# Performance work log

Measured on AMD Instinct MI355X. Metric: run time of the kernel, lower is better.

The kernel has to match this reference:

```python
"""Hybrid decoder trunk: DEPTH layers, each with sandwich-normalised parallel token mixers followed by a sandwich-normalised SwiGLU FFN.

Three token mixers read the same RMS-normalised input through one combined input projection:
  A) multi-head latent attention (low-rank q / kv latents, decoupled shared rotary key),
  B) short gated depthwise convolution y = B * conv3(C * x_in),
  C) forgetting attention (softmax logits plus cumulative log forget-gate bias).
Each branch is projected to D_MODEL, the branches are merged with per-channel sigmoid gates
computed from the input, then one output projection. 16 learned meta tokens are prepended
before layer 0 and removed at the end.

Inputs : x (BATCH, SEQ, D_MODEL) float32 plus per-layer parameters (leading DEPTH axis).
Output : (BATCH, SEQ, D_MODEL).
"""
import jax, jax.numpy as jnp
from jax import lax
import numpy as np

D_MODEL = 2048
BATCH = 4
SEQ = 2048
DEPTH = 4

N_META = 16
BLOCK = 128
EPS = 1e-6
NEG_INF = -1e30
ROPE_THETA = 10000.0
MLA_HEADS = 8
MLA_Q_RANK = 512
MLA_KV_RANK = 512
MLA_NOPE = 128
MLA_ROPE = 64
MLA_V = 128
CONV_WIDTH = 1024
CONV_K = 3
FOX_HEADS = 8
FOX_HEAD_DIM = 128
FORGET_BIAS_MEAN = 2.0
N_BRANCH = 3
BRANCH_WIDTH = 1024
D_FF = -(-8 * D_MODEL // (3 * 256)) * 256
FOX_WIDTH = FOX_HEADS * FOX_HEAD_DIM
IN_SPLITS = (MLA_Q_RANK, MLA_KV_RANK, MLA_ROPE,
             CONV_WIDTH, CONV_WIDTH, CONV_WIDTH,
             FOX_WIDTH, FOX_WIDTH, FOX_WIDTH, FOX_HEADS,
             N_BRANCH * D_MODEL)
D_IN = sum(IN_SPLITS)


def _split_points():
    return [int(v) for v in np.cumsum(IN_SPLITS)[:-1]]


def rms_norm(x, g):
    xf = x.astype(jnp.float32)
    y = xf * lax.rsqrt(jnp.mean(xf * xf, axis=-1, keepdims=True) + EPS) * g.astype(jnp.float32)
    return y.astype(x.dtype)


def rope_tables(length):
    inv_freq = 1.0 / (ROPE_THETA ** (jnp.arange(0, MLA_ROPE, 2, dtype=jnp.float32) / MLA_ROPE))
    ang = jnp.arange(length, dtype=jnp.float32)[:, None] * inv_freq[None, :]
    return jnp.cos(ang)[:, None, :], jnp.sin(ang)[:, None, :]


def apply_rope(x, cos, sin):
    xf = x.astype(jnp.float32)
    x1, x2 = xf[..., : MLA_ROPE // 2], xf[..., MLA_ROPE // 2:]
    return jnp.concatenate([x1 * cos - x2 * sin, x1 * sin + x2 * cos], axis=-1).astype(x.dtype)


def to_heads(t, n_heads):
    b, l, _ = t.shape
    return t.reshape(b, l, n_heads, -1).transpose(0, 2, 1, 3)


def blocked_causal_attention(q, k, v, scale, decay=None):
    """Causal softmax attention swept over 128-query blocks.
    q, k: (B, H, L, dk); v: (B, H, L, dv); decay: optional (B, H, L) float32 cumulative
    log forget gates c, adding c[t] - c[s] to logit[t, s].
    The sequence is front-padded so real tokens start on a block boundary and the
    meta tokens form a leading partial block; padded keys are masked."""
    b, h, l, _ = q.shape
    pad = (-l) % BLOCK
    padw = ((0, 0), (0, 0), (pad, 0), (0, 0))
    qp, kp, vp = jnp.pad(q, padw), jnp.pad(k, padw), jnp.pad(v, padw)
    lp = l + pad
    nb = lp // BLOCK
    kpos = jnp.arange(lp)
    key_ok = kpos >= pad
    q_blocks = qp.reshape(b, h, nb, BLOCK, -1).transpose(2, 0, 1, 3, 4)
    dp = None if decay is None else jnp.pad(decay, ((0, 0), (0, 0), (pad, 0)))

    def attend(qi, i, di):
        s = jnp.einsum('bhqd,bhkd->bhqk', qi, kp, preferred_element_type=jnp.float32) * scale
        if di is not None:
            s = s + (di[..., :, None] - dp[:, :, None, :])
        qpos = i * BLOCK + jnp.arange(BLOCK)
        mask = (kpos[None, :] <= qpos[:, None]) & key_ok[None, :]
        p = jax.nn.softmax(jnp.where(mask, s, NEG_INF), axis=-1).astype(vp.dtype)
        return jnp.einsum('bhqk,bhkd->bhqd', p, vp)

    idx = jnp.arange(nb)
    if decay is None:
        out = lax.map(lambda a: attend(a[0], a[1], None), (q_blocks, idx))
    else:
        d_blocks = dp.reshape(b, h, nb, BLOCK).transpose(2, 0, 1, 3)
        out = lax.map(lambda a: attend(a[0], a[1], a[2]), (q_blocks, idx, d_blocks))
    out = out.transpose(1, 2, 0, 3, 4).reshape(b, h, lp, -1)
    return out[:, :, pad:]


def hybrid_mixer(h, w_in, b_forget, g_q_lat, g_kv_lat, w_uq, w_ukv, conv_w, w_branch, w_out, cos, sin):
    b, l, _ = h.shape
    proj = h @ w_in
    (c_q, c_kv, k_pe, conv_b, conv_c, conv_x,
     f_q, f_k, f_v, f_logit, gate_logit) = jnp.split(proj, _split_points(), axis=-1)

    q = (rms_norm(c_q, g_q_lat) @ w_uq).reshape(b, l, MLA_HEADS, MLA_NOPE + MLA_ROPE)
    q_nope, q_pe = q[..., :MLA_NOPE], apply_rope(q[..., MLA_NOPE:], cos, sin)
    kv = (rms_norm(c_kv, g_kv_lat) @ w_ukv).reshape(b, l, MLA_HEADS, MLA_NOPE + MLA_V)
    k_nope, v_a = kv[..., :MLA_NOPE], kv[..., MLA_NOPE:]
    k_pe = apply_rope(k_pe[:, :, None, :], cos, sin)
    q_a = jnp.concatenate([q_nope, q_pe], axis=-1)
    k_a = jnp.concatenate([k_nope, jnp.broadcast_to(k_pe, (b, l, MLA_HEADS, MLA_ROPE))], axis=-1)
    o_a = blocked_causal_attention(q_a.transpose(0, 2, 1, 3), k_a.transpose(0, 2, 1, 3),
                                   v_a.transpose(0, 2, 1, 3), (MLA_NOPE + MLA_ROPE) ** -0.5)
    o_a = o_a.transpose(0, 2, 1, 3).reshape(b, l, MLA_HEADS * MLA_V)

    u = conv_c * conv_x
    u = lax.conv_general_dilated(u, conv_w[:, None, :].astype(u.dtype), window_strides=(1,),
                                 padding=[(CONV_K - 1, 0)], dimension_numbers=('NWC', 'WIO', 'NWC'),
                                 feature_group_count=CONV_WIDTH)
    o_b = conv_b * u

    log_f = jax.nn.log_sigmoid(f_logit.astype(jnp.float32) + b_forget.astype(jnp.float32))
    c = jnp.cumsum(log_f, axis=1).transpose(0, 2, 1)
    o_c = blocked_causal_attention(to_heads(f_q, FOX_HEADS), to_heads(f_k, FOX_HEADS),
                                   to_heads(f_v, FOX_HEADS), FOX_HEAD_DIM ** -0.5, decay=c)
    o_c = o_c.transpose(0, 2, 1, 3).reshape(b, l, FOX_WIDTH)

    o = jnp.stack([o_a, o_b, o_c], axis=2)
    y = jnp.einsum('blnw,nwd->blnd', o, w_branch)
    gates = jax.nn.sigmoid(gate_logit.astype(jnp.float32)).astype(h.dtype).reshape(b, l, N_BRANCH, D_MODEL)
    merged = jnp.sum(gates * y, axis=2)
    return merged @ w_out


def swiglu(h, w_ffn_in, w_ffn_out):
    g, u = jnp.split(h @ w_ffn_in, 2, axis=-1)
    return (jax.nn.silu(g) * u) @ w_ffn_out


def setup_inputs(seed: int = 0) -> dict:
    key = jax.random.key(seed)
    ks = jax.random.split(key, 18)
    f32 = jnp.float32

    def dense(k, shape, fan_in):
        return jax.random.normal(k, shape, f32) * fan_in ** -0.5

    def gain(k, shape):
        return 1.0 + 0.05 * jax.random.normal(k, shape, f32)

    return {
        "x": jax.random.normal(ks[0], (BATCH, SEQ, D_MODEL), f32),
        "meta": jax.random.normal(ks[1], (N_META, D_MODEL), f32),
        "w_in": dense(ks[2], (DEPTH, D_MODEL, D_IN), D_MODEL),
        "b_forget": FORGET_BIAS_MEAN + 0.1 * jax.random.normal(ks[3], (DEPTH, FOX_HEADS), f32),
        "g_q_lat": gain(ks[4], (DEPTH, MLA_Q_RANK)),
        "g_kv_lat": gain(ks[5], (DEPTH, MLA_KV_RANK)),
        "w_uq": dense(ks[6], (DEPTH, MLA_Q_RANK, MLA_HEADS * (MLA_NOPE + MLA_ROPE)), MLA_Q_RANK),
        "w_ukv": dense(ks[7], (DEPTH, MLA_KV_RANK, MLA_HEADS * (MLA_NOPE + MLA_V)), MLA_KV_RANK),
        "conv_w": dense(ks[8], (DEPTH, CONV_K, CONV_WIDTH), CONV_K),
        "w_branch": dense(ks[9], (DEPTH, N_BRANCH, BRANCH_WIDTH, D_MODEL), BRANCH_WIDTH),
        "w_out": dense(ks[10], (DEPTH, D_MODEL, D_MODEL), D_MODEL),
        "w_ffn_in": dense(ks[11], (DEPTH, D_MODEL, 2 * D_FF), D_MODEL),
        "w_ffn_out": dense(ks[12], (DEPTH, D_FF, D_MODEL), D_FF),
        "g_mix_pre": gain(ks[13], (DEPTH, D_MODEL)),
        "g_mix_post": gain(ks[14], (DEPTH, D_MODEL)),
        "g_ffn_pre": gain(ks[15], (DEPTH, D_MODEL)),
        "g_ffn_post": gain(ks[16], (DEPTH, D_MODEL)),
    }


def reference(x, meta, w_in, b_forget, g_q_lat, g_kv_lat, w_uq, w_ukv, conv_w, w_branch, w_out,
              w_ffn_in, w_ffn_out, g_mix_pre, g_mix_post, g_ffn_pre, g_ffn_post):
    b, s, _ = x.shape
    length = N_META + s
    h = jnp.concatenate([jnp.broadcast_to(meta[None].astype(x.dtype), (b, N_META, D_MODEL)), x], axis=1)
    cos, sin = rope_tables(length)
    for layer in range(DEPTH):
        hn = rms_norm(h, g_mix_pre[layer])
        mix = hybrid_mixer(hn, w_in[layer], b_forget[layer], g_q_lat[layer], g_kv_lat[layer],
                           w_uq[layer], w_ukv[layer], conv_w[layer], w_branch[layer], w_out[layer], cos, sin)
        h = h + rms_norm(mix, g_mix_post[layer])
        hn = rms_norm(h, g_ffn_pre[layer])
        h = h + rms_norm(swiglu(hn, w_ffn_in[layer], w_ffn_out[layer]), g_ffn_post[layer])
    return h[:, N_META:]
```

## Files before the change

kernel.hip:

```cpp
#include <hip/hip_runtime.h>
#include <cstdio>
#include <cstdint>

#ifndef MK_ONE_LAUNCH
#define MK_ONE_LAUNCH 1
#endif
#ifndef FAST_GEMM
#define FAST_GEMM 1
#endif
#ifndef FAST_ATTN
#define FAST_ATTN 1
#endif

#define GAS __attribute__((address_space(1)))
#define LAS __attribute__((address_space(3)))
typedef unsigned short bf16_t;
typedef short bf16x8 __attribute__((ext_vector_type(8)));
typedef float f32x4 __attribute__((ext_vector_type(4)));
typedef float f32x2 __attribute__((ext_vector_type(2)));
typedef unsigned u32x4 __attribute__((ext_vector_type(4)));
typedef unsigned u32x2 __attribute__((ext_vector_type(2)));
typedef __bf16 bf16x2_t __attribute__((ext_vector_type(2)));

constexpr int DM = 2048, NBATCH = 4, SEQ = 2048, DEPTH = 4, NMETA = 16, LSEQ = SEQ + NMETA;
// ... 122 lines not shown
__device__ __forceinline__ void tile_decode(int L, int nM, int nN, int& pm, int& pn) {
    const int nwg = nM * nN; int wgid = L;
    { const int q = nwg / 8, r = nwg % 8, xcd = wgid % 8, off = wgid / 8; wgid = (xcd < r ? xcd * (q + 1) : r * (q + 1) + (xcd - r) * q) + off; }
    const int nig = 8 * nN, gid = wgid / nig, fm = gid * 8, gsz = (nM - fm) < 8 ? (nM - fm) : 8;
    pm = fm + ((wgid % nig) % gsz); pn = (wgid % nig) / gsz;
}
struct SchedPlain {
    const char* A; const char* B; int lda, ldb, nN, G, c;
    __device__ __forceinline__ bool next(int i, Unit& u) const {
        const int L = i * G + c; if (L >= NPM * nN) return false;
        tile_decode(L, NPM, nN, u.pm, u.pn); u.tag = 0;
        u.A = A + (size_t)u.pm * 256 * lda * 2; u.B = B + (size_t)u.pn * 256 * ldb * 2; return true;
    }
};
struct SchedG2 {
    const char* Akv; const char* Bkv; const char* Aq; const char* Bq; int G, c;
    __device__ __forceinline__ bool next(int i, Unit& u) const {
        int L = i * G + c; if (L >= NPM * 14) return false;
        if (L < NPM * 8) { tile_decode(L, NPM, 8, u.pm, u.pn); u.tag = 0; u.A = Akv + (size_t)u.pm * 256 * 1024; u.B = Bkv + (size_t)u.pn * 256 * 1024; }
        else { L -= NPM * 8; tile_decode(L, NPM, 6, u.pm, u.pn); u.tag = 1; u.A = Aq + (size_t)u.pm * 256 * 1024; u.B = Bq + (size_t)u.pn * 256 * 1024; }
        return true;
    }
};
struct SchedG3 {
    const char* A; const char* B; int G, c;
    __device__ __forceinline__ bool next(int i, Unit& u) const {
        const int br = i % 3, L = (i / 3) * G + c; if (L >= NPM * 8) return false;
        tile_decode(L, NPM, 8, u.pm, u.pn); u.tag = br;
        u.A = A + ((size_t)u.pm * 256 * 3072 + br * 1024) * 2; u.B = B + ((size_t)u.pn * 256 * 3072 + br * 1024) * 2; return true;
    }
};

__device__ __forceinline__ void st_bf4(bf16_t* p, f32x4 v) { u32x2 w; w.x = cvtpk(v[0], v[1]); w.y = cvtpk(v[2], v[3]); *(u32x2*)p = w; }
struct EpiG1 {
    static constexpr bool CHAIN = false;
    bf16_t* proj; float* misc; const float* rstd;
    __device__ __forceinline__ void operator()(int, int row, int pn, int cj, f32x4& lo, f32x4& hi) const {
        const float rs = rstd[row]; lo = lo * rs; hi = hi * rs;
        if (pn >= PC_GATE / 256) {
#pragma unroll
            for (int e = 0; e < 4; ++e) { lo[e] = fmaxf(sigmoidf_(lo[e]), 7.888609052210118e-31f); hi[e] = fmaxf(sigmoidf_(hi[e]), 7.888609052210118e-31f); }
        }
        bf16_t* p = proj + (size_t)row * N1 + pn * 256 + cj;
        st_bf4(p, lo); st_bf4(p + 128, hi);
        if (pn == PC_MISC / 256) *(f32x4*)(misc + (size_t)row * 128 + cj) = lo;
    }
};
struct EpiG2 {
    static constexpr bool CHAIN = false;
    bf16_t* qa; bf16_t* ka; bf16_t* va; const float* rope;
    __device__ __forceinline__ void qcols(int row, int col, f32x4 v) const {
        const int h = col / HQK, j = col - h * HQK;
        if (j >= 128) {
            const int i0 = (j - 128) >> 1; const float* rp = rope + ((size_t)t_of(row) * 32 + i0) * 2;
            const f32x4 cs = *(const f32x4*)rp;
            v = (f32x4){v[0] * cs[0] - v[1] * cs[1], v[0] * cs[1] + v[1] * cs[0], v[2] * cs[2] - v[3] * cs[3], v[2] * cs[3] + v[3] * cs[2]};
        }
        st_bf4(qa + (size_t)row * 1536 + col, v);
    }
    __device__ __forceinline__ void operator()(int tag, int row, int pn, int cj, f32x4& lo, f32x4& hi) const {
        if (tag == 0) { st_bf4(ka + (size_t)row * 1536 + pn * HQK + cj, lo); st_bf4(va + (size_t)row * 1024 + pn * 128 + cj, hi); }
        else { qcols(row, pn * 256 + cj, lo); qcols(row, pn * 256 + 128 + cj, hi); }
    }
};
struct EpiG3 {
    static constexpr bool CHAIN = true;
    const bf16_t* proj; bf16_t* merged;
    __device__ __forceinline__ void one(int tag, int row, int col, f32x4& v) const {
        const bf16_t* gp = proj + (size_t)row * N1 + PC_GATE + tag * DM + col;
        const u32x2 g = *(const u32x2*)gp;
        f32x4 f = {bflo(g.x), bfhi(g.x), bflo(g.y), bfhi(g.y)};
        if (tag < 2) { const u32x2 gn = *(const u32x2*)(gp + DM);
            f = (f32x4){f[0] * __builtin_amdgcn_rcpf(bflo(gn.x)), f[1] * __builtin_amdgcn_rcpf(bfhi(gn.x)), f[2] * __builtin_amdgcn_rcpf(bflo(gn.y)), f[3] * __builtin_amdgcn_rcpf(bfhi(gn.y))}; }
        v = v * f;
        if (tag == 2) st_bf4(merged + (size_t)row * DM + col, v);
    }
    __device__ __forceinline__ void operator()(int tag, int row, int pn, int cj, f32x4& lo, f32x4& hi) const { one(tag, row, pn * 256 + cj, lo); one(tag, row, pn * 256 + 128 + cj, hi); }
};
struct EpiF32 {
    static constexpr bool CHAIN = false;
    float* out;
    __device__ __forceinline__ void operator()(int, int row, int pn, int cj, f32x4& lo, f32x4& hi) const {
        float* p = out + (size_t)row * DM + pn * 256 + cj; *(f32x4*)p = lo; *(f32x4*)(p + 128) = hi;
    }
};
struct EpiG5 {
    static constexpr bool CHAIN = false;
    bf16_t* act; const float* rstd;
    __device__ __forceinline__ void operator()(int, int row, int pn, int cj, f32x4& lo, f32x4& hi) const {
        const float rs = rstd[row]; lo = lo * rs; hi = hi * rs;
        f32x4 v;
#pragma unroll
        for (int e = 0; e < 4; ++e) v[e] = lo[e] * sigmoidf_(lo[e]) * hi[e];
        st_bf4(act + (size_t)row * DFF + pn * 128 + cj, v);
    }
};

template <class EF, class Sched>
__device__ __forceinline__ void gemm_simple(int K, int lda, int ldb, const Sched& S, const EF& E) {
    const int tid = threadIdx.x, wid = tid >> 6, lane = tid & 63, wr = wid >> 2, q = wid & 3, fr = lane & 15, fq = lane >> 4;
    Unit u;
#pragma unroll 1
    for (int i = 0; S.next(i, u); ++i) {
        const bf16_t* Ab = (const bf16_t*)u.A; const bf16_t* Bb = (const bf16_t*)u.B;
#pragma unroll 1
        for (int rb = 0; rb < 8; ++rb) {
            const int rloc = wr * 128 + rb * 16 + fr;
            f32x4 acc[4] = {};
            static_assert(!EF::CHAIN, "gemm_simple: no chained epilogues");
            const bf16_t* ap = Ab + (size_t)rloc * lda + fq * 8;
            const bf16_t* bp[4];
#pragma unroll
            for (int n = 0; n < 4; ++n) bp[n] = Bb + (size_t)((n >> 1) * 128 + q * 32 + (n & 1) * 16 + fr) * ldb + fq * 8;
#pragma unroll 2
            for (int k = 0; k < K; k += 32) {
                const bf16x8 a = *(const bf16x8*)(ap + k);
#pragma unroll
                for (int n = 0; n < 4; ++n) { const bf16x8 b = *(const bf16x8*)(bp[n] + k); acc[n] = __builtin_amdgcn_mfma_f32_16x16x32_bf16(b, a, acc[n], 0, 0, 0); }
            }
            const int row = u.pm * 256 + rloc;
#pragma unroll
            for (int n = 0; n < 2; ++n) E(u.tag, row, u.pn, q * 32 + n * 16 + 4 * fq, acc[n], acc[2 + n]);
        }
    }
}

namespace pg8 {
constexpr int BK = 64, HALF = 128, HTB = HALF * BK * 2, STAGE_BYTES = 8 * HTB;
__device__ __forceinline__ int lds_byte(int r, int c) { const int st = (r >> 4) * 2 + (c >> 5), rr = r & 15, cc = c & 31, ob = rr * 64 + cc * 2; return st * 1024 + (ob ^ (((ob >> 9) & 1) << 5)); }
__device__ __forceinline__ void stage_rc(int b, int& R, int& C) { const int st = b / 1024, sb = b % 1024, swz = sb ^ (((sb >> 9) & 1) << 5); R = (st >> 1) * 16 + swz / 64; C = (st & 1) * 32 + (swz % 64) / 2; }

template <class EF, class Sched, bool ALIGN_EPI>
__device__ __forceinline__ void gemm_phase(LAS unsigned char* lds, const int K, const int lda, const int ldb, const Sched& S, const EF& E) {
    int tid = threadIdx.x; asm volatile("" : "+v"(tid));
    const int wid = __builtin_amdgcn_readfirstlane(tid >> 6), lane = tid & 63, wr = wid >> 2, wc = wid & 3, fr = lane & 15, fq = lane >> 4;
    const int nt = K / BK;
    unsigned voffA[2], voffB[2];
#pragma unroll
    for (int i = 0; i < 2; ++i) { int R, C; stage_rc(tid * 16 + i * 8192, R, C); voffA[i] = (unsigned)(R * lda + C) * 2u; voffB[i] = (unsigned)(R * ldb + C) * 2u; }
    const size_t kstep = (size_t)(BK * 2);
    const size_t hstepA = (size_t)HALF * lda * 2, hstepB = (size_t)HALF * ldb * 2;
    const unsigned ldsw = (unsigned)wid * 1024u;
    const int aoff = lds_byte(wr * 64 + fr, fq * 8), boff = lds_byte(wc * 32 + fr, fq * 8);
#define PG8_SA(b, h) (((b) * 2 + (h)) * HTB)
#define PG8_SB(b, h) ((4 + (b) * 2 + (h)) * HTB)
#define PG8_STAGE(bufoff, gbase, voff) do { _Pragma("unroll") for (int _i = 0; _i < 2; ++_i) \
        __builtin_amdgcn_global_load_lds((const unsigned*)((const char*)(gbase) + (voff)[_i]), (LAS unsigned*)(lds + (bufoff) + ldsw + _i * 8192), 16, 0, 0); } while (0)
#define PG8_LDA(dst, b, h) do { _Pragma("unroll") for (int m = 0; m < 4; ++m) _Pragma("unroll") for (int k = 0; k < 2; ++k) dst[m][k] = *(const LAS bf16x8*)(lds + PG8_SA(b, h) + aoff + m * 2048 + k * 1024); } while (0)
#define PG8_LDB(dst, b, h) do { _Pragma("unroll") for (int n = 0; n < 2; ++n) _Pragma("unroll") for (int k = 0; k < 2; ++k) dst[n][k] = *(const LAS bf16x8*)(lds + PG8_SB(b, h) + boff + n * 2048 + k * 1024); } while (0)
#define PG8_MMA(ai, bj, At, Bt) do { __builtin_amdgcn_s_setprio(1); _Pragma("unroll") for (int m = 0; m < 4; ++m) _Pragma("unroll") for (int n = 0; n < 2; ++n) _Pragma("unroll") for (int k = 0; k < 2; ++k) \
        acc[ai][bj][m][n] = __builtin_amdgcn_mfma_f32_16x16x32_bf16(Bt[n][k], At[m][k], acc[ai][bj][m][n], 0, 0, 0); __builtin_amdgcn_s_setprio(0); } while (0)
#define PG8_WAIT_V(n) asm volatile("s_waitcnt vmcnt(" #n ")" ::: "memory")
#define PG8_WAIT_L(n) asm volatile("s_waitcnt lgkmcnt(" #n ")" ::: "memory")
#define PG8_BAR __builtin_amdgcn_s_barrier()
#define PG8_SCHED __builtin_amdgcn_sched_barrier(0)
    Unit cur, nxt; int ui = 0;
    if (!S.next(0, cur)) return;
    f32x4 acc[2][2][4][2];
#pragma unroll
    for (int a = 0; a < 2; ++a)
#pragma unroll
        for (int b = 0; b < 2; ++b)
#pragma unroll
            for (int m = 0; m < 4; ++m)
#pragma unroll
                for (int n = 0; n < 2; ++n) acc[a][b][m][n] = (f32x4){0.f, 0.f, 0.f, 0.f};
    bf16x8 At[4][2], B0[2][2], B1[2][2];
    const char* cA = cur.A; const char* cB = cur.B;
    PG8_STAGE(PG8_SB(0, 0), cB, voffB); PG8_STAGE(PG8_SB(0, 1), cB + hstepB, voffB); PG8_STAGE(PG8_SA(0, 0), cA, voffA); PG8_STAGE(PG8_SA(0, 1), cA + hstepA, voffA);
    if (wr == 1) PG8_BAR;
    PG8_WAIT_V(2); PG8_BAR;
    PG8_STAGE(PG8_SB(1, 0), cB + kstep, voffB); PG8_STAGE(PG8_SA(1, 0), cA + kstep, voffA); PG8_STAGE(PG8_SB(1, 1), cB + hstepB + kstep, voffB);
    PG8_WAIT_V(6); PG8_BAR;
    for (;;) {
        const bool has_next = S.next(ui + 1, nxt);
        const char* nA = has_next ? nxt.A : cA; const char* nB = has_next ? nxt.B : cB;
        for (int t = 0; t < nt; t += 2) {
            const bool last = (t == nt - 2);
            const char* a1 = cA + (size_t)(t + 1) * kstep;
            const char* a2 = last ? nA : cA + (size_t)(t + 2) * kstep; const char* b2 = last ? nB : cB + (size_t)(t + 2) * kstep;
            const char* a3 = a2 + kstep; const char* b3 = b2 + kstep;
            PG8_LDB(B0, 0, 0); PG8_LDB(B1, 0, 1); PG8_SCHED; PG8_LDA(At, 0, 0); PG8_STAGE(PG8_SA(1, 1), a1 + hstepA, voffA);
            PG8_WAIT_V(8); PG8_WAIT_L(0); PG8_BAR; PG8_MMA(0, 0, At, B0); PG8_MMA(0, 1, At, B1); PG8_BAR; PG8_SCHED;
            PG8_LDA(At, 0, 1); PG8_STAGE(PG8_SB(0, 0), b2, voffB); PG8_STAGE(PG8_SB(0, 1), b2 + hstepB, voffB); PG8_STAGE(PG8_SA(0, 0), a2, voffA);
            PG8_WAIT_V(8); PG8_WAIT_L(0); PG8_BAR; PG8_MMA(1, 0, At, B0); PG8_MMA(1, 1, At, B1); PG8_BAR; PG8_SCHED;
            PG8_LDB(B0, 1, 0); PG8_LDB(B1, 1, 1); PG8_SCHED; PG8_LDA(At, 1, 0); PG8_STAGE(PG8_SA(0, 1), a2 + hstepA, voffA);
            PG8_WAIT_V(8); PG8_WAIT_L(0); PG8_BAR; PG8_MMA(0, 0, At, B0); PG8_MMA(0, 1, At, B1); PG8_BAR; PG8_SCHED;
            PG8_LDA(At, 1, 1); PG8_STAGE(PG8_SB(1, 0), b3, voffB); PG8_STAGE(PG8_SB(1, 1), b3 + hstepB, voffB); PG8_STAGE(PG8_SA(1, 0), a3, voffA);
            PG8_WAIT_V(8); PG8_WAIT_L(0); PG8_BAR; PG8_MMA(1, 0, At, B0); PG8_MMA(1, 1, At, B1); PG8_BAR; PG8_SCHED;
        }
        if constexpr (ALIGN_EPI) { if (wr == 0) PG8_BAR; }
        {
#pragma unroll
            for (int ai = 0; ai < 2; ++ai)
#pragma unroll
                for (int m = 0; m < 4; ++m) { const int row = cur.pm * 256 + ai * HALF + wr * 64 + m * 16 + fr;
#pragma unroll
                    for (int n = 0; n < 2; ++n) E(cur.tag, row, cur.pn, wc * 32 + n * 16 + 4 * fq, acc[ai][0][m][n], acc[ai][1][m][n]); }
        }
        if (!has_next) break;
        if (!EF::CHAIN || cur.tag == 2) {
#pragma unroll
        for (int a = 0; a < 2; ++a)
#pragma unroll
            for (int b = 0; b < 2; ++b)
#pragma unroll
                for (int m = 0; m < 4; ++m)
#pragma unroll
                    for (int n = 0; n < 2; ++n) acc[a][b][m][n] = (f32x4){0.f, 0.f, 0.f, 0.f};
        }
        cur = nxt; cA = nA; cB = nB; ++ui;
        if constexpr (ALIGN_EPI) { if (wr == 1) PG8_BAR; }
    }
    PG8_WAIT_V(0);
    if constexpr (!ALIGN_EPI) { if (wr == 0) PG8_BAR; }
    PG8_BAR;
#undef PG8_SA
#undef PG8_SB
#undef PG8_STAGE
#undef PG8_LDA
#undef PG8_LDB
#undef PG8_MMA
#undef PG8_WAIT_V
#undef PG8_WAIT_L
#undef PG8_BAR
#undef PG8_SCHED
}
}

template <class EF, class Sched>
__device__ __forceinline__ void run_gemm(LAS unsigned char* lds, int K, int lda, int ldb, const Sched& S, const EF& E) {
#if FAST_GEMM
    pg8::gemm_phase<EF, Sched, true>(lds, K, lda, ldb, S, E);
#else
    gemm_simple<EF, Sched>(K, lda, ldb, S, E);
#endif
}

template <class EF>
__device__ __forceinline__ void skinny_gemm(LAS unsigned char* lds, const bf16_t* A, int lda, const bf16_t* Bt, int ldb, int K, int nitems, int nbr, int tag0, const EF& E, int G, int bid) {
    int tid = threadIdx.x; asm volatile("" : "+v"(tid));
    const int wid = __builtin_amdgcn_readfirstlane(tid >> 6), lane = tid & 63, fr = lane & 15, fq = lane >> 4;
    LAS f32x4* red = (LAS f32x4*)lds;
    const int kw = K / 8;
#pragma unroll 1
    for (int p = G - 1 - bid; p < nitems; p += G) {
        const int pn = p >> 3, q = p & 7;
        f32x4 tlo = {0.f, 0.f, 0.f, 0.f}, thi = {0.f, 0.f, 0.f, 0.f};
#pragma unroll 1
        for (int br = 0; br < nbr; ++br) {
            const bf16_t* ap = A + (size_t)fr * lda + br * K + wid * kw + fq * 8;
            const bf16_t* blo = Bt + (size_t)(pn * 256 + q * 16 + fr) * ldb + br * K + wid * kw + fq * 8;
            const bf16_t* bhi = blo + (size_t)128 * ldb;
            f32x4 alo = {0.f, 0.f, 0.f, 0.f}, ahi = {0.f, 0.f, 0.f, 0.f};
#pragma unroll 4
            for (int k = 0; k < kw; k += 32) { const bf16x8 a = *(const bf16x8*)(ap + k), b0 = *(const bf16x8*)(blo + k), b1 = *(const bf16x8*)(bhi + k);
                alo = __builtin_amdgcn_mfma_f32_16x16x32_bf16(b0, a, alo, 0, 0, 0); ahi = __builtin_amdgcn_mfma_f32_16x16x32_bf16(b1, a, ahi, 0, 0, 0); }
            red[(wid * 64 + lane) * 2] = alo; red[(wid * 64 + lane) * 2 + 1] = ahi;
            __syncthreads();
            if (wid == 0) {
#pragma unroll
                for (int w = 0; w < 8; ++w) { tlo += red[(w * 64 + lane) * 2]; thi += red[(w * 64 + lane) * 2 + 1]; }
                E(tag0 + br, MREAL + fr, pn, q * 16 + 4 * fq, tlo, thi);
                if (!EF::CHAIN) { tlo = (f32x4){0.f, 0.f, 0.f, 0.f}; thi = (f32x4){0.f, 0.f, 0.f, 0.f}; }
            }
            __syncthreads();
        }
    }
}

__device__ __forceinline__ int perm_col(int kind, int n) {
    if (kind == 0) {
        if (n < 1024) return n;
        if (n < 1280) { const int j = n - 1024; return j < 64 ? 1024 + j : (j < 72 ? 7232 + (j - 64) : -1); }
        if (n < PC_FQ) return 1088 + (n - 1280);
        if (n < PC_GATE) return 4160 + (n - PC_FQ);
        return 7240 + (n - PC_GATE);
    }
    if (kind == 1) {
        const int h = n / HQK, j = n - h * HQK; if (j < 128) return n; const int p = j - 128; return h * HQK + 128 + (p >> 1) + 32 * (p & 1);
    }
    if (kind == 2) {
        const int tl = n >> 8, j = n & 255; return j < 128 ? tl * 128 + j : DFF + tl * 128 + (j - 128);
    }
    return n;
}
__device__ __forceinline__ void transpose_item(const float* W, int Nsrc, bf16_t* WT, int ldd, int koff, int kind, LAS float* scr, int kb, int nb, int lane) {
    const int k0 = 64 * kb, n0 = 32 * nb; const int sc = perm_col(kind, n0 + (lane & 31));
#pragma unroll 8
    for (int i = 0; i < 32; ++i) { const int kk = 2 * i + (lane >> 5); scr[kk * 33 + (lane & 31)] = sc >= 0 ? W[(size_t)(k0 + kk) * Nsrc + sc] : 0.f; }
    LDS_WAIT(); asm volatile("" ::: "memory");
    const int c = lane & 7;
#pragma unroll
    for (int j = 0; j < 4; ++j) { const int n = (lane >> 3) + 8 * j; const LAS float* s = scr + (8 * c) * 33 + n;
        u32x4 o; o.x = cvtpk(s[0 * 33], s[1 * 33]); o.y = cvtpk(s[2 * 33], s[3 * 33]); o.z = cvtpk(s[4 * 33], s[5 * 33]); o.w = cvtpk(s[6 * 33], s[7 * 33]);
        *(u32x4*)(WT + (size_t)(n0 + n) * ldd + koff + k0 + 8 * c) = o; }
    LDS_WAIT(); asm volatile("" ::: "memory");
}
__device__ __forceinline__ void transpose_item64(const float* W, int Nsrc, bf16_t* WT, int ldd, int koff, int kind, LAS float* scr, int kb, int nb, int lane) {
    const int k0 = 64 * kb, n0 = 64 * nb, n4 = (lane & 15) * 4; const int sc = perm_col(kind, n0 + n4);
#pragma unroll 8
// ... 528 lines not shown
    float* H = (float*)(ws + WS_H); bf16_t* HN = (bf16_t*)(ws + WS_HN); bf16_t* PROJ = (bf16_t*)(ws + WS_PROJ); float* MISC = (float*)(ws + WS_MISC);
    bf16_t* CQN = (bf16_t*)(ws + WS_CQN); bf16_t* CKVN = (bf16_t*)(ws + WS_CKVN); bf16_t* QA = (bf16_t*)(ws + WS_QA); bf16_t* KA = (bf16_t*)(ws + WS_KA); bf16_t* VA = (bf16_t*)(ws + WS_VA);
    float* CB = (float*)(ws + WS_CB); bf16_t* OCAT = (bf16_t*)(ws + WS_OCAT); float* MIXF = (float*)(ws + WS_MIXF); bf16_t* MERGED = (bf16_t*)(ws + WS_MERGED); bf16_t* ACT = (bf16_t*)(ws + WS_ACT);
    float* ROPE = (float*)(ws + WS_ROPE); float* RSTD = (float*)(ws + WS_RSTD);

    for (int u = tid; u < (LDS_BYTES - RING_BYTES) / 4; u += NTHREADS) ((LAS unsigned*)(lds + RING_BYTES))[u] = 0u;
    __syncthreads();
    const int lo = args.ph_lo, hi = args.ph_hi;
    XcdBarrier bar; bar.bar = (unsigned*)(ws + WS_CTL) + 4096; bar.x = 0; bar.st = nullptr;
    if (hi - lo > 1) bar = xcd_barrier_post((unsigned*)(ws + WS_CTL) + 4096, MISCW + 8);
#ifndef SKIPMASK
#define SKIPMASK 0
#endif
#ifndef REPMASK
#define REPMASK 0
#endif
#define REP(k) for (int rep_ = 0; rep_ < 1 + ((REPMASK >> ((k) == 0 ? 0 : 1 + ((k) - 1) % 10)) & 1); ++rep_)
#define IN(k) (lo <= (k) && (k) < hi && !((SKIPMASK >> ((k) == 0 ? 0 : 1 + ((k) - 1) % 10)) & 1))
#define SEAM(k) do { if (IN(k) && IN((k) + 1)) xcd_barrier(bar); } while (0)

    if (IN(0)) REP(0) {
        if (rep_) xcd_barrier(bar);
        p0_weights(in, ws, lds, gw, NGW, wave, lane);
        p0_rope(ROPE, bid * NTHREADS + tid, G * NTHREADS);
        t_norm(0, false, in, H, H, nullptr, HN, RSTD, nullptr, nullptr, in.g_mix_pre, gw, NGW, lane);
    }
    SEAM(0);
#pragma unroll 1
    for (int l = 0; l < DEPTH; ++l) {
        const int pb = 1 + 10 * l;
        const unsigned char* wl = ws + WS_W + (size_t)l * W_LAYER;
        if (IN(pb + 0)) REP(pb + 0) {
            if (rep_) xcd_barrier(bar);
            SchedPlain S{(const char*)HN, (const char*)(wl + WO_W1), DM, DM, N1T, G, bid}; EpiG1 E{PROJ, MISC, RSTD};
            run_gemm(lds, DM, DM, DM, S, E);
            skinny_gemm(lds, HN + (size_t)MREAL * DM, DM, (const bf16_t*)(wl + WO_W1), DM, DM, N1 / 32, 1, 0, E, G, bid);
        }
        SEAM(pb + 0);
        if (IN(pb + 1)) REP(pb + 1) { if (rep_) xcd_barrier(bar); t1_phase(l, in, PROJ, MISC, CQN, CKVN, KA, OCAT, CB, ROPE, (LAS float*)(lds + wave * 16384), gw, NGW, lane); }
        SEAM(pb + 1);
        if (IN(pb + 2)) REP(pb + 2) {
            if (rep_) xcd_barrier(bar);
            SchedG2 S{(const char*)CKVN, (const char*)(wl + WO_WUKV), (const char*)CQN, (const char*)(wl + WO_WUQ), G, bid}; EpiG2 E{QA, KA, VA, ROPE};
            run_gemm(lds, 512, 512, 512, S, E);
            skinny_gemm(lds, CKVN + (size_t)MREAL * 512, 512, (const bf16_t*)(wl + WO_WUKV), 512, 512, 2048 / 32, 1, 0, E, G, bid);
            skinny_gemm(lds, CQN + (size_t)MREAL * 512, 512, (const bf16_t*)(wl + WO_WUQ), 512, 512, 1536 / 32, 1, 1, E, G, bid);
        }
        SEAM(pb + 2);
        if (IN(pb + 3)) REP(pb + 3) {
            if (rep_) xcd_barrier(bar);
#if FAST_ATTN
            attn_fast((char*)lds_raw, PROJ, QA, KA, VA, CB, OCAT, vcu, G);
            attn_naive(lds, PROJ, QA, KA, VA, CB, OCAT, NMETA, 1, gw, NGW, wave, lane);
#else
            attn_naive(lds, PROJ, QA, KA, VA, CB, OCAT, LSEQ, NBATCH, gw, NGW, wave, lane);
#endif
        }
        SEAM(pb + 3);
        if (IN(pb + 4)) REP(pb + 4) {
            if (rep_) xcd_barrier(bar);
            SchedG3 S{(const char*)OCAT, (const char*)(wl + WO_WBR), G, bid}; EpiG3 E{PROJ, MERGED};
            run_gemm(lds, 1024, 3072, 3072, S, E);
            skinny_gemm(lds, OCAT + (size_t)MREAL * 3072, 3072, (const bf16_t*)(wl + WO_WBR), 3072, 1024, DM / 32, 3, 0, E, G, bid);
        }
        SEAM(pb + 4);
        if (IN(pb + 5)) REP(pb + 5) {
            if (rep_) xcd_barrier(bar);
            SchedPlain S{(const char*)MERGED, (const char*)(wl + WO_WOUT), DM, DM, 8, G, bid}; EpiF32 E{MIXF};
            run_gemm(lds, DM, DM, DM, S, E);
            skinny_gemm(lds, MERGED + (size_t)MREAL * DM, DM, (const bf16_t*)(wl + WO_WOUT), DM, DM, DM / 32, 1, 0, E, G, bid);
        }
        SEAM(pb + 5);
        if (IN(pb + 6)) REP(pb + 6) { const bool dry = (REPMASK >> 7 & 1) && rep_ == 0; if (rep_) xcd_barrier(bar);
            t_norm(1, false, in, H, dry ? (float*)ACT : H, MIXF, dry ? PROJ : HN, dry ? MISC : RSTD, nullptr, in.g_mix_post + l * DM, in.g_ffn_pre + l * DM, gw, NGW, lane); }
        SEAM(pb + 6);
        if (IN(pb + 7)) REP(pb + 7) {
            if (rep_) xcd_barrier(bar);
            SchedPlain S{(const char*)HN, (const char*)(wl + WO_WF1), DM, DM, 2 * DFF / 256, G, bid}; EpiG5 E{ACT, RSTD};
            run_gemm(lds, DM, DM, DM, S, E);
            skinny_gemm(lds, HN + (size_t)MREAL * DM, DM, (const bf16_t*)(wl + WO_WF1), DM, DM, 2 * DFF / 32, 1, 0, E, G, bid);
        }
        SEAM(pb + 7);
        if (IN(pb + 8)) REP(pb + 8) {
            if (rep_) xcd_barrier(bar);
            SchedPlain S{(const char*)ACT, (const char*)(wl + WO_WF2), DFF, DFF, 8, G, bid}; EpiF32 E{MIXF};
            run_gemm(lds, DFF, DFF, DFF, S, E);
            skinny_gemm(lds, ACT + (size_t)MREAL * DFF, DFF, (const bf16_t*)(wl + WO_WF2), DFF, DFF, DM / 32, 1, 0, E, G, bid);
        }
        SEAM(pb + 8);
        if (IN(pb + 9)) REP(pb + 9) { const bool dry = (REPMASK >> 10 & 1) && rep_ == 0; if (rep_) xcd_barrier(bar);
            t_norm(1, l == DEPTH - 1, in, H, dry ? (float*)ACT : H, MIXF, dry ? PROJ : HN, dry ? MISC : RSTD, dry ? (float*)ACT : args.out, in.g_ffn_post + l * DM, in.g_mix_pre + (l + 1 < DEPTH ? l + 1 : 0) * DM, gw, NGW, lane); }
        SEAM(pb + 9);
    }
#undef IN
#undef SEAM
}

extern "C" void kernel_launch(void* const* d_in, const int* in_sizes, int n_in, void* d_out, int out_size, void* d_ws, size_t ws_size, hipStream_t stream) {
    static int grid = 0;
    if (grid == 0) {
        if (n_in != 17 || out_size != MREAL * DM || ws_size < WS_END) { fprintf(stderr, "kernel_launch: unexpected shapes: n_in %d out %d ws %zu (need %zu)\n", n_in, out_size, ws_size, (size_t)WS_END); grid = -1; return; }
        int dev = 0, cus = 0, per_cu = 0;
        if (hipGetDevice(&dev) != hipSuccess || hipDeviceGetAttribute(&cus, hipDeviceAttributeMultiprocessorCount, dev) != hipSuccess) { grid = -1; return; }
        if (hipFuncSetAttribute((const void*)fwd, hipFuncAttributeMaxDynamicSharedMemorySize, LDS_BYTES) != hipSuccess) { fprintf(stderr, "kernel_launch: hipFuncSetAttribute failed\n"); grid = -1; return; }
        if (hipOccupancyMaxActiveBlocksPerMultiprocessor(&per_cu, (const void*)fwd, NTHREADS, LDS_BYTES) != hipSuccess || per_cu < 1) fprintf(stderr, "kernel_launch: occupancy query says %d\n", per_cu);
        (void)hipGetLastError();
        grid = cus;
    }
    if (grid < 0) return;
    (void)hipMemsetAsync((char*)d_ws + WS_CTL, 0, CTL_ZERO_BYTES, stream);
    Args a{};
    for (int i = 0; i < 17; ++i) a.in[i] = (const float*)d_in[i];
    a.out = (float*)d_out; a.ws = (unsigned char*)d_ws;
#if MK_ONE_LAUNCH
    a.ph_lo = 0; a.ph_hi = NPHASES;
    hipLaunchKernelGGL(fwd, dim3(grid), dim3(NTHREADS), LDS_BYTES, stream, a);
#else
    for (int p = 0; p < NPHASES; ++p) { a.ph_lo = p; a.ph_hi = p + 1; hipLaunchKernelGGL(fwd, dim3(grid), dim3(NTHREADS), LDS_BYTES, stream, a); }
#endif
}
// ... 1 lines not shown
```

Before: 6.471 ms.

## Widen GEMM epilogue stores via B-row permutation and restructure skinny meta-row GEMM

Permutes the B-operand row mapping in the LDS staging so each lane holds 8 consecutive output columns, which lets the epilogues emit 16-byte bf16 stores instead of two 8-byte ones. The epilogues are refactored into calc/store4/store8 parts under a CRTP base. The skinny GEMM for the meta-token rows now batches loads eight k-steps deep and double-buffers the LDS reduction area. It also reduces all three branches before one gated merge, cutting per-branch syncthreads, and restricts the work to blocks left idle by the main tile schedule. Adds an EPIREP epilogue-repeat probe hook that is off by default, and relies on the permutation being consistent with the MFMA output layout.

```diff
diff --git a/kernel.hip b/kernel.hip
--- a/kernel.hip
+++ b/kernel.hip
@@ -178,39 +178,54 @@
 };
 
 __device__ __forceinline__ void st_bf4(bf16_t* p, f32x4 v) { u32x2 w; w.x = cvtpk(v[0], v[1]); w.y = cvtpk(v[2], v[3]); *(u32x2*)p = w; }
-struct EpiG1 {
-    static constexpr bool CHAIN = false;
+__device__ __forceinline__ void st_bf8(bf16_t* p, f32x4 a, f32x4 b) { u32x4 w; w.x = cvtpk(a[0], a[1]); w.y = cvtpk(a[2], a[3]); w.z = cvtpk(b[0], b[1]); w.w = cvtpk(b[2], b[3]); *(u32x4*)p = w; }
+template <class D> struct EpiBase {
+    __device__ __forceinline__ void operator()(int tag, int row, int pn, int cj, f32x4& lo, f32x4& hi) const { const D& d = *static_cast<const D*>(this); d.calc(tag, row, pn, cj, lo, hi); d.store4(tag, row, pn, cj, lo, hi); }
+    __device__ __forceinline__ void w8(int tag, int row, int pn, int cj, f32x4& l0, f32x4& l1, f32x4& h0, f32x4& h1) const { const D& d = *static_cast<const D*>(this);
+        d.calc(tag, row, pn, cj, l0, h0); d.calc(tag, row, pn, cj + 4, l1, h1); d.store8(tag, row, pn, cj, l0, l1, h0, h1); }
+};
+struct EpiG1 : EpiBase<EpiG1> {
+    static constexpr bool CHAIN = false, EPIPROBE = true;
     bf16_t* proj; float* misc; const float* rstd;
-    __device__ __forceinline__ void operator()(int, int row, int pn, int cj, f32x4& lo, f32x4& hi) const {
+    __device__ __forceinline__ void calc(int, int row, int pn, int, f32x4& lo, f32x4& hi) const {
         const float rs = rstd[row]; lo = lo * rs; hi = hi * rs;
         if (pn >= PC_GATE / 256) {
 #pragma unroll
             for (int e = 0; e < 4; ++e) { lo[e] = fmaxf(sigmoidf_(lo[e]), 7.888609052210118e-31f); hi[e] = fmaxf(sigmoidf_(hi[e]), 7.888609052210118e-31f); }
         }
-        bf16_t* p = proj + (size_t)row * N1 + pn * 256 + cj;
-        st_bf4(p, lo); st_bf4(p + 128, hi);
+    }
+    __device__ __forceinline__ void store4(int, int row, int pn, int cj, const f32x4& lo, const f32x4& hi) const {
+        bf16_t* p = proj + (size_t)row * N1 + pn * 256 + cj; st_bf4(p, lo); st_bf4(p + 128, hi);
         if (pn == PC_MISC / 256) *(f32x4*)(misc + (size_t)row * 128 + cj) = lo;
     }
+    __device__ __forceinline__ void store8(int, int row, int pn, int cj, const f32x4& l0, const f32x4& l1, const f32x4& h0, const f32x4& h1) const {
+        bf16_t* p = proj + (size_t)row * N1 + pn * 256 + cj; st_bf8(p, l0, l1); st_bf8(p + 128, h0, h1);
+        if (pn == PC_MISC / 256) { float* q = misc + (size_t)row * 128 + cj; *(f32x4*)q = l0; *(f32x4*)(q + 4) = l1; }
+    }
 };
-struct EpiG2 {
-    static constexpr bool CHAIN = false;
+struct EpiG2 : EpiBase<EpiG2> {
+    static constexpr bool CHAIN = false, EPIPROBE = false;
     bf16_t* qa; bf16_t* ka; bf16_t* va; const float* rope;
-    __device__ __forceinline__ void qcols(int row, int col, f32x4 v) const {
+    __device__ __forceinline__ void rot(int row, int col, f32x4& v) const {
         const int h = col / HQK, j = col - h * HQK;
         if (j >= 128) {
             const int i0 = (j - 128) >> 1; const float* rp = rope + ((size_t)t_of(row) * 32 + i0) * 2;
             const f32x4 cs = *(const f32x4*)rp;
             v = (f32x4){v[0] * cs[0] - v[1] * cs[1], v[0] * cs[1] + v[1] * cs[0], v[2] * cs[2] - v[3] * cs[3], v[2] * cs[3] + v[3] * cs[2]};
         }
-        st_bf4(qa + (size_t)row * 1536 + col, v);
-    }
-    __device__ __forceinline__ void operator()(int tag, int row, int pn, int cj, f32x4& lo, f32x4& hi) const {
+    }
+    __device__ __forceinline__ void calc(int tag, int row, int pn, int cj, f32x4& lo, f32x4& hi) const { if (tag != 0) { rot(row, pn * 256 + cj, lo); rot(row, pn * 256 + 128 + cj, hi); } }
+    __device__ __forceinline__ void store4(int tag, int row, int pn, int cj, const f32x4& lo, const f32x4& hi) const {
         if (tag == 0) { st_bf4(ka + (size_t)row * 1536 + pn * HQK + cj, lo); st_bf4(va + (size_t)row * 1024 + pn * 128 + cj, hi); }
-        else { qcols(row, pn * 256 + cj, lo); qcols(row, pn * 256 + 128 + cj, hi); }
+        else { bf16_t* p = qa + (size_t)row * 1536 + pn * 256 + cj; st_bf4(p, lo); st_bf4(p + 128, hi); }
+    }
+    __device__ __forceinline__ void store8(int tag, int row, int pn, int cj, const f32x4& l0, const f32x4& l1, const f32x4& h0, const f32x4& h1) const {
+        if (tag == 0) { st_bf8(ka + (size_t)row * 1536 + pn * HQK + cj, l0, l1); st_bf8(va + (size_t)row * 1024 + pn * 128 + cj, h0, h1); }
+        else { bf16_t* p = qa + (size_t)row * 1536 + pn * 256 + cj; st_bf8(p, l0, l1); st_bf8(p + 128, h0, h1); }
     }
 };
-struct EpiG3 {
-    static constexpr bool CHAIN = true;
+struct EpiG3 : EpiBase<EpiG3> {
+    static constexpr bool CHAIN = true, EPIPROBE = false;
     const bf16_t* proj; bf16_t* merged;
     __device__ __forceinline__ void one(int tag, int row, int col, f32x4& v) const {
         const bf16_t* gp = proj + (size_t)row * N1 + PC_GATE + tag * DM + col;
@@ -219,27 +234,37 @@
         if (tag < 2) { const u32x2 gn = *(const u32x2*)(gp + DM);
             f = (f32x4){f[0] * __builtin_amdgcn_rcpf(bflo(gn.x)), f[1] * __builtin_amdgcn_rcpf(bfhi(gn.x)), f[2] * __builtin_amdgcn_rcpf(bflo(gn.y)), f[3] * __builtin_amdgcn_rcpf(bfhi(gn.y))}; }
         v = v * f;
-        if (tag == 2) st_bf4(merged + (size_t)row * DM + col, v);
-    }
-    __device__ __forceinline__ void operator()(int tag, int row, int pn, int cj, f32x4& lo, f32x4& hi) const { one(tag, row, pn * 256 + cj, lo); one(tag, row, pn * 256 + 128 + cj, hi); }
+    }
+    __device__ __forceinline__ void calc(int tag, int row, int pn, int cj, f32x4& lo, f32x4& hi) const { one(tag, row, pn * 256 + cj, lo); one(tag, row, pn * 256 + 128 + cj, hi); }
+    __device__ __forceinline__ void store4(int tag, int row, int pn, int cj, const f32x4& lo, const f32x4& hi) const { if (tag == 2) { bf16_t* p = merged + (size_t)row * DM + pn * 256 + cj; st_bf4(p, lo); st_bf4(p + 128, hi); } }
+    __device__ __forceinline__ void store8(int tag, int row, int pn, int cj, const f32x4& l0, const f32x4& l1, const f32x4& h0, const f32x4& h1) const {
+        if (tag == 2) { bf16_t* p = merged + (size_t)row * DM + pn * 256 + cj; st_bf8(p, l0, l1); st_bf8(p + 128, h0, h1); } }
+    __device__ __forceinline__ void g3(int row, int col, const f32x4 (&y)[3]) const {
+        f32x4 v = {0.f, 0.f, 0.f, 0.f};
+#pragma unroll
+        for (int br = 0; br < 3; ++br) { const u32x2 g = *(const u32x2*)(proj + (size_t)row * N1 + PC_GATE + br * DM + col); v += y[br] * (f32x4){bflo(g.x), bfhi(g.x), bflo(g.y), bfhi(g.y)}; }
+        st_bf4(merged + (size_t)row * DM + col, v);
+    }
+    __device__ __forceinline__ void gated3(int row, int pn, int cj, const f32x4 (&lo)[3], const f32x4 (&hi)[3]) const { g3(row, pn * 256 + cj, lo); g3(row, pn * 256 + 128 + cj, hi); }
 };
-struct EpiF32 {
-    static constexpr bool CHAIN = false;
+struct EpiF32 : EpiBase<EpiF32> {
+    static constexpr bool CHAIN = false, EPIPROBE = false;
     float* out;
-    __device__ __forceinline__ void operator()(int, int row, int pn, int cj, f32x4& lo, f32x4& hi) const {
-        float* p = out + (size_t)row * DM + pn * 256 + cj; *(f32x4*)p = lo; *(f32x4*)(p + 128) = hi;
-    }
+    __device__ __forceinline__ void calc(int, int, int, int, f32x4&, f32x4&) const {}
+    __device__ __forceinline__ void store4(int, int row, int pn, int cj, const f32x4& lo, const f32x4& hi) const { float* p = out + (size_t)row * DM + pn * 256 + cj; *(f32x4*)p = lo; *(f32x4*)(p + 128) = hi; }
+    __device__ __forceinline__ void store8(int, int row, int pn, int cj, const f32x4& l0, const f32x4& l1, const f32x4& h0, const f32x4& h1) const {
+        float* p = out + (size_t)row * DM + pn * 256 + cj; *(f32x4*)p = l0; *(f32x4*)(p + 4) = l1; *(f32x4*)(p + 128) = h0; *(f32x4*)(p + 132) = h1; }
 };
-struct EpiG5 {
-    static constexpr bool CHAIN = false;
+struct EpiG5 : EpiBase<EpiG5> {
+    static constexpr bool CHAIN = false, EPIPROBE = false;
     bf16_t* act; const float* rstd;
-    __device__ __forceinline__ void operator()(int, int row, int pn, int cj, f32x4& lo, f32x4& hi) const {
+    __device__ __forceinline__ void calc(int, int row, int, int, f32x4& lo, f32x4& hi) const {
         const float rs = rstd[row]; lo = lo * rs; hi = hi * rs;
-        f32x4 v;
-#pragma unroll
-        for (int e = 0; e < 4; ++e) v[e] = lo[e] * sigmoidf_(lo[e]) * hi[e];
-        st_bf4(act + (size_t)row * DFF + pn * 128 + cj, v);
-    }
+#pragma unroll
+        for (int e = 0; e < 4; ++e) lo[e] = lo[e] * sigmoidf_(lo[e]) * hi[e];
+    }
+    __device__ __forceinline__ void store4(int, int row, int pn, int cj, const f32x4& lo, const f32x4&) const { st_bf4(act + (size_t)row * DFF + pn * 128 + cj, lo); }
+    __device__ __forceinline__ void store8(int, int row, int pn, int cj, const f32x4& l0, const f32x4& l1, const f32x4&, const f32x4&) const { st_bf8(act + (size_t)row * DFF + pn * 128 + cj, l0, l1); }
 };
 
 template <class EF, class Sched>
@@ -274,6 +299,7 @@
 namespace pg8 {
 constexpr int BK = 64, HALF = 128, HTB = HALF * BK * 2, STAGE_BYTES = 8 * HTB;
 __device__ __forceinline__ int lds_byte(int r, int c) { const int st = (r >> 4) * 2 + (c >> 5), rr = r & 15, cc = c & 31, ob = rr * 64 + cc * 2; return st * 1024 + (ob ^ (((ob >> 9) & 1) << 5)); }
+__device__ __forceinline__ int perm32(int rho) { const int n = rho >> 4, i = rho & 15; return 8 * (i >> 2) + 4 * n + (i & 3); }
 __device__ __forceinline__ void stage_rc(int b, int& R, int& C) { const int st = b / 1024, sb = b % 1024, swz = sb ^ (((sb >> 9) & 1) << 5); R = (st >> 1) * 16 + swz / 64; C = (st & 1) * 32 + (swz % 64) / 2; }
 
 template <class EF, class Sched, bool ALIGN_EPI>
@@ -283,7 +309,8 @@
     const int nt = K / BK;
     unsigned voffA[2], voffB[2];
 #pragma unroll
-    for (int i = 0; i < 2; ++i) { int R, C; stage_rc(tid * 16 + i * 8192, R, C); voffA[i] = (unsigned)(R * lda + C) * 2u; voffB[i] = (unsigned)(R * ldb + C) * 2u; }
+    for (int i = 0; i < 2; ++i) { int R, C; stage_rc(tid * 16 + i * 8192, R, C); const int Rb = (R & ~31) + perm32(R & 31);
+        voffA[i] = (unsigned)(R * lda + C) * 2u; voffB[i] = (unsigned)(Rb * ldb + C) * 2u; }
     const size_t kstep = (size_t)(BK * 2);
     const size_t hstepA = (size_t)HALF * lda * 2, hstepB = (size_t)HALF * ldb * 2;
     const unsigned ldsw = (unsigned)wid * 1024u;
@@ -336,13 +363,22 @@
             PG8_WAIT_V(8); PG8_WAIT_L(0); PG8_BAR; PG8_MMA(1, 0, At, B0); PG8_MMA(1, 1, At, B1); PG8_BAR; PG8_SCHED;
         }
         if constexpr (ALIGN_EPI) { if (wr == 0) PG8_BAR; }
+#ifndef EPIREP
+#define EPIREP 0
+#endif
+        if constexpr (EF::EPIPROBE) { for (int er = 0; er < EPIREP; ++er) {
+#pragma unroll
+            for (int ai = 0; ai < 2; ++ai)
+#pragma unroll
+                for (int m = 0; m < 4; ++m) { const int row = cur.pm * 256 + ai * HALF + wr * 64 + m * 16 + fr;
+                    f32x4 l0_ = acc[ai][0][m][0], l1_ = acc[ai][0][m][1], h0_ = acc[ai][1][m][0], h1_ = acc[ai][1][m][1]; E.w8(cur.tag, row, cur.pn, wc * 32 + 8 * fq, l0_, l1_, h0_, h1_); }
+            asm volatile("" ::: "memory"); } }
         {
 #pragma unroll
             for (int ai = 0; ai < 2; ++ai)
 #pragma unroll
                 for (int m = 0; m < 4; ++m) { const int row = cur.pm * 256 + ai * HALF + wr * 64 + m * 16 + fr;
-#pragma unroll
-                    for (int n = 0; n < 2; ++n) E(cur.tag, row, cur.pn, wc * 32 + n * 16 + 4 * fq, acc[ai][0][m][n], acc[ai][1][m][n]); }
+                    E.w8(cur.tag, row, cur.pn, wc * 32 + 8 * fq, acc[ai][0][m][0], acc[ai][0][m][1], acc[ai][1][m][0], acc[ai][1][m][1]); }
         }
         if (!has_next) break;
         if (!EF::CHAIN || cur.tag == 2) {
@@ -383,36 +419,44 @@
 #endif
 }
 
-template <class EF>
-__device__ __forceinline__ void skinny_gemm(LAS unsigned char* lds, const bf16_t* A, int lda, const bf16_t* Bt, int ldb, int K, int nitems, int nbr, int tag0, const EF& E, int G, int bid) {
+template <int NBR, class EF>
+__device__ __forceinline__ void skinny_gemm(LAS unsigned char* lds, const bf16_t* A, int lda, const bf16_t* Bt, int ldb, int K, int nitems, int tag0, const EF& E, int G, int bid, int nspread) {
     int tid = threadIdx.x; asm volatile("" : "+v"(tid));
     const int wid = __builtin_amdgcn_readfirstlane(tid >> 6), lane = tid & 63, fr = lane & 15, fq = lane >> 4;
-    LAS f32x4* red = (LAS f32x4*)lds;
-    const int kw = K / 8;
+    const int slot = G - 1 - bid; if (slot >= nspread) return;
+    const int kw = K / 8; int par = 0;
 #pragma unroll 1
-    for (int p = G - 1 - bid; p < nitems; p += G) {
+    for (int p = slot; p < nitems; p += nspread) {
         const int pn = p >> 3, q = p & 7;
-        f32x4 tlo = {0.f, 0.f, 0.f, 0.f}, thi = {0.f, 0.f, 0.f, 0.f};
-#pragma unroll 1
-        for (int br = 0; br < nbr; ++br) {
+        LAS f32x4* red = (LAS f32x4*)(lds + par * 49152); par ^= 1;
+#pragma unroll
+        for (int br = 0; br < NBR; ++br) {
             const bf16_t* ap = A + (size_t)fr * lda + br * K + wid * kw + fq * 8;
             const bf16_t* blo = Bt + (size_t)(pn * 256 + q * 16 + fr) * ldb + br * K + wid * kw + fq * 8;
             const bf16_t* bhi = blo + (size_t)128 * ldb;
             f32x4 alo = {0.f, 0.f, 0.f, 0.f}, ahi = {0.f, 0.f, 0.f, 0.f};
-#pragma unroll 4
-            for (int k = 0; k < kw; k += 32) { const bf16x8 a = *(const bf16x8*)(ap + k), b0 = *(const bf16x8*)(blo + k), b1 = *(const bf16x8*)(bhi + k);
-                alo = __builtin_amdgcn_mfma_f32_16x16x32_bf16(b0, a, alo, 0, 0, 0); ahi = __builtin_amdgcn_mfma_f32_16x16x32_bf16(b1, a, ahi, 0, 0, 0); }
-            red[(wid * 64 + lane) * 2] = alo; red[(wid * 64 + lane) * 2 + 1] = ahi;
-            __syncthreads();
-            if (wid == 0) {
-#pragma unroll
-                for (int w = 0; w < 8; ++w) { tlo += red[(w * 64 + lane) * 2]; thi += red[(w * 64 + lane) * 2 + 1]; }
-                E(tag0 + br, MREAL + fr, pn, q * 16 + 4 * fq, tlo, thi);
-                if (!EF::CHAIN) { tlo = (f32x4){0.f, 0.f, 0.f, 0.f}; thi = (f32x4){0.f, 0.f, 0.f, 0.f}; }
+#pragma unroll 1
+            for (int k0 = 0; k0 < kw; k0 += 256) {
+                bf16x8 a[8], b0[8], b1[8];
+#pragma unroll
+                for (int j = 0; j < 8; ++j) if (k0 + 32 * j < kw) { a[j] = *(const bf16x8*)(ap + k0 + 32 * j); b0[j] = *(const bf16x8*)(blo + k0 + 32 * j); b1[j] = *(const bf16x8*)(bhi + k0 + 32 * j); }
+#pragma unroll
+                for (int j = 0; j < 8; ++j) if (k0 + 32 * j < kw) { alo = __builtin_amdgcn_mfma_f32_16x16x32_bf16(b0[j], a[j], alo, 0, 0, 0); ahi = __builtin_amdgcn_mfma_f32_16x16x32_bf16(b1[j], a[j], ahi, 0, 0, 0); }
             }
-            __syncthreads();
-        }
-    }
+            red[((wid * 64 + lane) * NBR + br) * 2] = alo; red[((wid * 64 + lane) * NBR + br) * 2 + 1] = ahi;
+        }
+        __syncthreads();
+        if (wid == 0) {
+            f32x4 tlo[NBR], thi[NBR];
+#pragma unroll
+            for (int br = 0; br < NBR; ++br) { tlo[br] = (f32x4){0.f, 0.f, 0.f, 0.f}; thi[br] = (f32x4){0.f, 0.f, 0.f, 0.f};
+#pragma unroll
+                for (int w = 0; w < 8; ++w) { tlo[br] += red[((w * 64 + lane) * NBR + br) * 2]; thi[br] += red[((w * 64 + lane) * NBR + br) * 2 + 1]; } }
+            if constexpr (NBR == 1) E(tag0, MREAL + fr, pn, q * 16 + 4 * fq, tlo[0], thi[0]);
+            else E.gated3(MREAL + fr, pn, q * 16 + 4 * fq, tlo, thi);
+        }
+    }
+    __syncthreads();
 }
 
 __device__ __forceinline__ int perm_col(int kind, int n) {
@@ -1007,19 +1051,19 @@
         const unsigned char* wl = ws + WS_W + (size_t)l * W_LAYER;
         if (IN(pb + 0)) REP(pb + 0) {
             if (rep_) xcd_barrier(bar);
-            SchedPlain S{(const char*)HN, (const char*)(wl + WO_W1), DM, DM, N1T, G, bid}; EpiG1 E{PROJ, MISC, RSTD};
+            SchedPlain S{(const char*)HN, (const char*)(wl + WO_W1), DM, DM, N1T, G, bid}; EpiG1 E{{}, PROJ, MISC, RSTD};
             run_gemm(lds, DM, DM, DM, S, E);
-            skinny_gemm(lds, HN + (size_t)MREAL * DM, DM, (const bf16_t*)(wl + WO_W1), DM, DM, N1 / 32, 1, 0, E, G, bid);
+            skinny_gemm<1>(lds, HN + (size_t)MREAL * DM, DM, (const bf16_t*)(wl + WO_W1), DM, DM, N1 / 32, 0, E, G, bid, G - (NPM * N1T) % G);
         }
         SEAM(pb + 0);
         if (IN(pb + 1)) REP(pb + 1) { if (rep_) xcd_barrier(bar); t1_phase(l, in, PROJ, MISC, CQN, CKVN, KA, OCAT, CB, ROPE, (LAS float*)(lds + wave * 16384), gw, NGW, lane); }
         SEAM(pb + 1);
         if (IN(pb + 2)) REP(pb + 2) {
             if (rep_) xcd_barrier(bar);
-            SchedG2 S{(const char*)CKVN, (const char*)(wl + WO_WUKV), (const char*)CQN, (const char*)(wl + WO_WUQ), G, bid}; EpiG2 E{QA, KA, VA, ROPE};
+            SchedG2 S{(const char*)CKVN, (const char*)(wl + WO_WUKV), (const char*)CQN, (const char*)(wl + WO_WUQ), G, bid}; EpiG2 E{{}, QA, KA, VA, ROPE};
             run_gemm(lds, 512, 512, 512, S, E);
-            skinny_gemm(lds, CKVN + (size_t)MREAL * 512, 512, (const bf16_t*)(wl + WO_WUKV), 512, 512, 2048 / 32, 1, 0, E, G, bid);
-            skinny_gemm(lds, CQN + (size_t)MREAL * 512, 512, (const bf16_t*)(wl + WO_WUQ), 512, 512, 1536 / 32, 1, 1, E, G, bid);
+            skinny_gemm<1>(lds, CKVN + (size_t)MREAL * 512, 512, (const bf16_t*)(wl + WO_WUKV), 512, 512, 2048 / 32, 0, E, G, bid, G - (NPM * 14) % G);
+            skinny_gemm<1>(lds, CQN + (size_t)MREAL * 512, 512, (const bf16_t*)(wl + WO_WUQ), 512, 512, 1536 / 32, 1, E, G, bid, G - (NPM * 14) % G);
         }
         SEAM(pb + 2);
         if (IN(pb + 3)) REP(pb + 3) {
@@ -1034,16 +1078,16 @@
         SEAM(pb + 3);
         if (IN(pb + 4)) REP(pb + 4) {
             if (rep_) xcd_barrier(bar);
-            SchedG3 S{(const char*)OCAT, (const char*)(wl + WO_WBR), G, bid}; EpiG3 E{PROJ, MERGED};
+            SchedG3 S{(const char*)OCAT, (const char*)(wl + WO_WBR), G, bid}; EpiG3 E{{}, PROJ, MERGED};
             run_gemm(lds, 1024, 3072, 3072, S, E);
-            skinny_gemm(lds, OCAT + (size_t)MREAL * 3072, 3072, (const bf16_t*)(wl + WO_WBR), 3072, 1024, DM / 32, 3, 0, E, G, bid);
+            skinny_gemm<3>(lds, OCAT + (size_t)MREAL * 3072, 3072, (const bf16_t*)(wl + WO_WBR), 3072, 1024, DM / 32, 0, E, G, bid, G);
         }
         SEAM(pb + 4);
         if (IN(pb + 5)) REP(pb + 5) {
             if (rep_) xcd_barrier(bar);
-            SchedPlain S{(const char*)MERGED, (const char*)(wl + WO_WOUT), DM, DM, 8, G, bid}; EpiF32 E{MIXF};
+            SchedPlain S{(const char*)MERGED, (const char*)(wl + WO_WOUT), DM, DM, 8, G, bid}; EpiF32 E{{}, MIXF};
             run_gemm(lds, DM, DM, DM, S, E);
-            skinny_gemm(lds, MERGED + (size_t)MREAL * DM, DM, (const bf16_t*)(wl + WO_WOUT), DM, DM, DM / 32, 1, 0, E, G, bid);
+            skinny_gemm<1>(lds, MERGED + (size_t)MREAL * DM, DM, (const bf16_t*)(wl + WO_WOUT), DM, DM, DM / 32, 0, E, G, bid, G);
         }
         SEAM(pb + 5);
         if (IN(pb + 6)) REP(pb + 6) { const bool dry = (REPMASK >> 7 & 1) && rep_ == 0; if (rep_) xcd_barrier(bar);
@@ -1051,16 +1095,16 @@
         SEAM(pb + 6);
         if (IN(pb + 7)) REP(pb + 7) {
             if (rep_) xcd_barrier(bar);
-            SchedPlain S{(const char*)HN, (const char*)(wl + WO_WF1), DM, DM, 2 * DFF / 256, G, bid}; EpiG5 E{ACT, RSTD};
+            SchedPlain S{(const char*)HN, (const char*)(wl + WO_WF1), DM, DM, 2 * DFF / 256, G, bid}; EpiG5 E{{}, ACT, RSTD};
             run_gemm(lds, DM, DM, DM, S, E);
-            skinny_gemm(lds, HN + (size_t)MREAL * DM, DM, (const bf16_t*)(wl + WO_WF1), DM, DM, 2 * DFF / 32, 1, 0, E, G, bid);
+            skinny_gemm<1>(lds, HN + (size_t)MREAL * DM, DM, (const bf16_t*)(wl + WO_WF1), DM, DM, 2 * DFF / 32, 0, E, G, bid, G - (NPM * 2 * DFF / 256) % G);
         }
         SEAM(pb + 7);
         if (IN(pb + 8)) REP(pb + 8) {
             if (rep_) xcd_barrier(bar);
-            SchedPlain S{(const char*)ACT, (const char*)(wl + WO_WF2), DFF, DFF, 8, G, bid}; EpiF32 E{MIXF};
+            SchedPlain S{(const char*)ACT, (const char*)(wl + WO_WF2), DFF, DFF, 8, G, bid}; EpiF32 E{{}, MIXF};
             run_gemm(lds, DFF, DFF, DFF, S, E);
-            skinny_gemm(lds, ACT + (size_t)MREAL * DFF, DFF, (const bf16_t*)(wl + WO_WF2), DFF, DFF, DM / 32, 1, 0, E, G, bid);
+            skinny_gemm<1>(lds, ACT + (size_t)MREAL * DFF, DFF, (const bf16_t*)(wl + WO_WF2), DFF, DFF, DM / 32, 0, E, G, bid, G);
         }
         SEAM(pb + 8);
         if (IN(pb + 9)) REP(pb + 9) { const bool dry = (REPMASK >> 10 & 1) && rep_ == 0; if (rep_) xcd_barrier(bar);
```

After: 6.310 ms. -2.5%, faster.
